# Kernel optimization log

Measured on AMD Instinct MI355X. Metric: run time of the kernel, lower is better.

The kernel has to match this reference:

```python
import jax, jax.numpy as jnp
from jax import lax
import numpy as np

D_MODEL = 1024
BATCH = 16
SEQ = 4096
DEPTH = 2
DEC_BATCH = 32
DEC_SEQ = 64
PAST_LEN = 4096

CHUNK = 64
N_MIXERS = 2
N_POOL_LAYERS = (DEPTH + 1) // 2
N_GDN_LAYERS = DEPTH // 2
EPS = 1e-6

POOL_EXPAND = 2
POOL_WIDTH = POOL_EXPAND * D_MODEL
POOL_WINDOWS = (2, 4, 8, 16)
N_POOL_GROUPS = len(POOL_WINDOWS)
POOL_GROUP_DIM = POOL_WIDTH // N_POOL_GROUPS
POOL_BUF = max(POOL_WINDOWS) - 1

GDN_HEAD_DIM = 128
GDN_QK_HEADS = D_MODEL // GDN_HEAD_DIM
GDN_V_HEADS = 2 * GDN_QK_HEADS
GDN_KEY_DIM = GDN_QK_HEADS * GDN_HEAD_DIM
GDN_VALUE_DIM = GDN_V_HEADS * GDN_HEAD_DIM
GDN_CONV_DIM = 2 * GDN_KEY_DIM + GDN_VALUE_DIM
GDN_CONV_WIDTH = 4
GDN_IN_DIM = GDN_CONV_DIM + GDN_VALUE_DIM + 2 * GDN_V_HEADS


def _rmsnorm(x, gain):
    xf = x.astype(jnp.float32)
    r = lax.rsqrt(jnp.mean(xf * xf, axis=-1, keepdims=True) + EPS)
    return xf * r * gain.astype(jnp.float32)


def _l2norm(x):
    xf = x.astype(jnp.float32)
    return xf * lax.rsqrt(jnp.sum(xf * xf, axis=-1, keepdims=True) + EPS)


def _pool_mixer(h, buf, start, w_in, w_group, scale, w_out):
    bsz, seqlen, _ = h.shape
    proj = h @ w_in
    u, z = proj[..., :POOL_WIDTH], proj[..., POOL_WIDTH:]
    ext = jnp.concatenate([buf.astype(u.dtype), u], axis=1)
    cs = jnp.cumsum(ext.astype(jnp.float32), axis=1)
    cs = jnp.pad(cs, ((0, 0), (1, 0), (0, 0)))
    pos = (start + jnp.arange(seqlen)).astype(jnp.float32)
    p = POOL_BUF
    pooled = []
    for gi, w in enumerate(POOL_WINDOWS):
        lo, hi = gi * POOL_GROUP_DIM, (gi + 1) * POOL_GROUP_DIM
        wsum = cs[:, p + 1:p + 1 + seqlen, lo:hi] - cs[:, p + 1 - w:p + 1 - w + seqlen, lo:hi]
        cnt = jnp.minimum(pos + 1.0, float(w))
        pooled.append(wsum / cnt[None, :, None])
    pooled = jnp.concatenate(pooled, axis=-1)
    d = (pooled - u.astype(jnp.float32)).reshape(bsz, seqlen, N_POOL_GROUPS, POOL_GROUP_DIM)
    y = jnp.einsum('blgc,gcd->blgd', d, w_group.astype(jnp.float32)).reshape(bsz, seqlen, POOL_WIDTH)
    y = y * scale.astype(jnp.float32) * jax.nn.silu(z.astype(jnp.float32))
    out = y.astype(h.dtype) @ w_out
    return out, ext[:, -POOL_BUF:]


def _chunked_gated_delta(q, k, v, g, beta, s0):
    bsz, seqlen, nh, dk = q.shape
    dv = v.shape[-1]
    c = min(CHUNK, seqlen)
    n = seqlen // c
    f32 = jnp.float32

    def blk(t):
        return t.astype(f32).reshape(bsz, n, c, nh, t.shape[-1]).transpose(0, 3, 1, 2, 4)

    qb, kb_, vb = blk(q), blk(k), blk(v)
    gb = g.astype(f32).reshape(bsz, n, c, nh).transpose(0, 3, 1, 2)
    bb = beta.astype(f32).reshape(bsz, n, c, nh).transpose(0, 3, 1, 2)
    gc = jnp.cumsum(gb, axis=-1)
    idx = jnp.arange(c)
    incl = idx[:, None] >= idx[None, :]
    strict = idx[:, None] > idx[None, :]
    diff = gc[..., :, None] - gc[..., None, :]
    decay = jnp.where(incl, jnp.exp(jnp.where(incl, diff, 0.0)), 0.0)
    kbeta = kb_ * bb[..., None]
    lmat = jnp.where(strict, jnp.einsum('bhncd,bhnjd->bhncj', kbeta, kb_) * decay, 0.0)
    rhs = jnp.concatenate([vb * bb[..., None], kbeta * jnp.exp(gc)[..., None]], axis=-1)
    sol = lax.linalg.triangular_solve(lmat, rhs, left_side=True, lower=True, unit_diagonal=True)
    value, kcd = sol[..., :dv], sol[..., dv:]
    aqk = jnp.einsum('bhncd,bhnjd->bhncj', qb, kb_) * decay
    qdec = qb * jnp.exp(gc)[..., None]
    glast = gc[..., -1]
    kdec = kb_ * jnp.exp(glast[..., None] - gc)[..., None]
    xs = tuple(jnp.moveaxis(t, 2, 0) for t in (value, kcd, aqk, qdec, kdec, glast))

    def step(s, inp):
        val, kc, a, qd, kd, gl = inp
        v_new = val - jnp.einsum('bhcd,bhde->bhce', kc, s)
        o = jnp.einsum('bhcd,bhde->bhce', qd, s) + jnp.einsum('bhcj,bhje->bhce', a, v_new)
        s = s * jnp.exp(gl)[..., None, None] + jnp.einsum('bhcd,bhce->bhde', kd, v_new)
        return s, o

    s_fin, o = lax.scan(step, s0.astype(f32), xs)
    o = o.transpose(1, 0, 3, 2, 4).reshape(bsz, seqlen, nh, dv)
    return o, s_fin


def _gdn_mixer(h, conv_buf, s0, w_in, conv_w, a_log, dt_bias, norm_w, w_out):
    bsz, seqlen, _ = h.shape
    proj = h @ w_in
    o1 = GDN_CONV_DIM
    o2 = o1 + GDN_VALUE_DIM
    o3 = o2 + GDN_V_HEADS
    qkv, z, a, b = proj[..., :o1], proj[..., o1:o2], proj[..., o2:o3], proj[..., o3:]
    ext = jnp.concatenate([conv_buf.astype(qkv.dtype), qkv], axis=1)
    conv = ext[:, 0:seqlen] * conv_w[0]
    for t in range(1, GDN_CONV_WIDTH):
        conv = conv + ext[:, t:t + seqlen] * conv_w[t]
    conv = jax.nn.silu(conv)
    q = conv[..., :GDN_KEY_DIM].reshape(bsz, seqlen, GDN_QK_HEADS, GDN_HEAD_DIM)
    k = conv[..., GDN_KEY_DIM:2 * GDN_KEY_DIM].reshape(bsz, seqlen, GDN_QK_HEADS, GDN_HEAD_DIM)
    v = conv[..., 2 * GDN_KEY_DIM:].reshape(bsz, seqlen, GDN_V_HEADS, GDN_HEAD_DIM)
    rep = GDN_V_HEADS // GDN_QK_HEADS
    q = jnp.repeat(_l2norm(q) * GDN_HEAD_DIM ** -0.5, rep, axis=2)
    k = jnp.repeat(_l2norm(k), rep, axis=2)
    beta = jax.nn.sigmoid(b.astype(jnp.float32))
    g = -jnp.exp(a_log.astype(jnp.float32)) * jax.nn.softplus(a.astype(jnp.float32) + dt_bias.astype(jnp.float32))
    o, s_new = _chunked_gated_delta(q, k, v, g, beta, s0)
    zg = jax.nn.silu(z.astype(jnp.float32)).reshape(bsz, seqlen, GDN_V_HEADS, GDN_HEAD_DIM)
    o = _rmsnorm(o, norm_w) * zg
    out = o.reshape(bsz, seqlen, GDN_VALUE_DIM).astype(h.dtype) @ w_out
    return out, ext[:, -(GDN_CONV_WIDTH - 1):], s_new


def _trunk(x, c, pool_bufs, conv_bufs, rec_states, start,
           norm_gain, ada_w, ada_b, pool_w_in, pool_w_group, pool_scale, pool_w_out,
           gdn_w_in, gdn_conv_w, gdn_a_log, gdn_dt_bias, gdn_norm_w, gdn_w_out, final_gain):
    new_pool, new_conv, new_rec = [], [], []
    for i in range(DEPTH):
        mod = jax.nn.silu(c) @ ada_w[i] + ada_b[i]
        shift, scale, gate = jnp.split(mod, 3, axis=-1)
        h = (_rmsnorm(x, norm_gain[i]) * (1.0 + scale[:, None, :]) + shift[:, None, :]).astype(x.dtype)
        j = i // N_MIXERS
        if i % N_MIXERS == 0:
            out, buf = _pool_mixer(h, pool_bufs[j], start, pool_w_in[j], pool_w_group[j],
                                   pool_scale[j], pool_w_out[j])
            new_pool.append(buf)
        else:
            out, cbuf, s_new = _gdn_mixer(h, conv_bufs[j], rec_states[j], gdn_w_in[j], gdn_conv_w[j],
                                          gdn_a_log[j], gdn_dt_bias[j], gdn_norm_w[j], gdn_w_out[j])
            new_conv.append(cbuf)
            new_rec.append(s_new)
        x = x + gate[:, None, :] * out
    y = _rmsnorm(x, final_gain).astype(x.dtype)
    return y, jnp.stack(new_pool), jnp.stack(new_conv), jnp.stack(new_rec)


def setup_inputs(seed: int = 0) -> dict:
    key = jax.random.key(seed)
    ks = jax.random.split(key, 24)
    f32 = jnp.float32

    def nrm(k, shape, s):
        return jax.random.normal(k, shape, f32) * s

    dt = jnp.exp(jax.random.uniform(ks[17], (N_GDN_LAYERS, GDN_V_HEADS), f32, np.log(0.001), np.log(0.1)))
    return {
        'x_prompt': nrm(ks[0], (BATCH, SEQ, D_MODEL), 1.0),
        'x_sample': nrm(ks[1], (DEC_BATCH, DEC_SEQ, D_MODEL), 1.0),
        'c_prompt': nrm(ks[2], (BATCH, D_MODEL), 1.0),
        'c_sample': nrm(ks[3], (DEC_BATCH, D_MODEL), 1.0),
        'state_pool': nrm(ks[4], (N_POOL_LAYERS, DEC_BATCH, POOL_BUF, POOL_WIDTH), 1.0),
        'state_conv': nrm(ks[5], (N_GDN_LAYERS, DEC_BATCH, GDN_CONV_WIDTH - 1, GDN_CONV_DIM), 1.0),
        'state_rec': nrm(ks[6], (N_GDN_LAYERS, DEC_BATCH, GDN_V_HEADS, GDN_HEAD_DIM, GDN_HEAD_DIM), GDN_HEAD_DIM ** -0.5),
        'norm_gain': 1.0 + nrm(ks[7], (DEPTH, D_MODEL), 0.05),
        'ada_w': nrm(ks[8], (DEPTH, D_MODEL, 3 * D_MODEL), 0.5 * D_MODEL ** -0.5),
        'ada_b': nrm(ks[9], (DEPTH, 3 * D_MODEL), 0.02),
        'pool_w_in': nrm(ks[10], (N_POOL_LAYERS, D_MODEL, 2 * POOL_WIDTH), D_MODEL ** -0.5),
        'pool_w_group': nrm(ks[11], (N_POOL_LAYERS, N_POOL_GROUPS, POOL_GROUP_DIM, POOL_GROUP_DIM), POOL_GROUP_DIM ** -0.5),
        'pool_scale': 1.0 + nrm(ks[12], (N_POOL_LAYERS, POOL_WIDTH), 0.1),
        'pool_w_out': nrm(ks[13], (N_POOL_LAYERS, POOL_WIDTH, D_MODEL), POOL_WIDTH ** -0.5),
        'gdn_w_in': nrm(ks[14], (N_GDN_LAYERS, D_MODEL, GDN_IN_DIM), D_MODEL ** -0.5),
        'gdn_conv_w': nrm(ks[15], (N_GDN_LAYERS, GDN_CONV_WIDTH, GDN_CONV_DIM), 0.5),
        'gdn_a_log': jnp.log(jax.random.uniform(ks[16], (N_GDN_LAYERS, GDN_V_HEADS), f32, 1.0, 16.0)),
        'gdn_dt_bias': jnp.log(jnp.expm1(dt)),
        'gdn_norm_w': 1.0 + nrm(ks[18], (N_GDN_LAYERS, GDN_HEAD_DIM), 0.05),
        'gdn_w_out': nrm(ks[19], (N_GDN_LAYERS, GDN_VALUE_DIM, D_MODEL), GDN_VALUE_DIM ** -0.5),
        'final_gain': 1.0 + nrm(ks[20], (D_MODEL,), 0.05),
    }


def reference(x_prompt, x_sample, c_prompt, c_sample, state_pool, state_conv, state_rec,
              norm_gain, ada_w, ada_b, pool_w_in, pool_w_group, pool_scale, pool_w_out,
              gdn_w_in, gdn_conv_w, gdn_a_log, gdn_dt_bias, gdn_norm_w, gdn_w_out, final_gain):
    nb = x_prompt.shape[0]
    zero_pool = jnp.zeros((N_POOL_LAYERS, nb, POOL_BUF, POOL_WIDTH), x_prompt.dtype)
    zero_conv = jnp.zeros((N_GDN_LAYERS, nb, GDN_CONV_WIDTH - 1, GDN_CONV_DIM), x_prompt.dtype)
    zero_rec = jnp.zeros((N_GDN_LAYERS, nb, GDN_V_HEADS, GDN_HEAD_DIM, GDN_HEAD_DIM), jnp.float32)
    y_prompt, pool_p, conv_p, rec_p = _trunk(
        x_prompt, c_prompt, zero_pool, zero_conv, zero_rec, 0,
        norm_gain, ada_w, ada_b, pool_w_in, pool_w_group, pool_scale, pool_w_out,
        gdn_w_in, gdn_conv_w, gdn_a_log, gdn_dt_bias, gdn_norm_w, gdn_w_out, final_gain)
    y_sample, pool_s, conv_s, rec_s = _trunk(
        x_sample, c_sample, state_pool, state_conv, state_rec, PAST_LEN,
        norm_gain, ada_w, ada_b, pool_w_in, pool_w_group, pool_scale, pool_w_out,
        gdn_w_in, gdn_conv_w, gdn_a_log, gdn_dt_bias, gdn_norm_w, gdn_w_out, final_gain)
    return (y_prompt, y_sample, pool_p, conv_p, rec_p, pool_s, conv_s, rec_s)
```

## Files before the change

kernel.hip:

```cpp
#include <hip/hip_runtime.h>
#include <hip/hip_cooperative_groups.h>
#include <cstdio>
namespace cg = cooperative_groups;

#define LAS __attribute__((address_space(3)))
typedef unsigned short bf16_t;
typedef short bf16x8 __attribute__((ext_vector_type(8)));
typedef short bf16x4 __attribute__((ext_vector_type(4)));
typedef float f32x4 __attribute__((ext_vector_type(4)));
typedef unsigned u32x4 __attribute__((ext_vector_type(4)));
typedef unsigned u32x2 __attribute__((ext_vector_type(2)));

constexpr int DM = 1024, TP = 65536, TS = 2048, T = TP + TS, NSEQ = 48, NCHUNK = T / 64;
constexpr int NT = 512, LDS_BYTES = 147456;
constexpr float EPS = 1e-6f;

constexpr size_t SZ_BIG = (size_t)T * 2048 * 2;
constexpr size_t WS_W1T = 0;
constexpr size_t WS_WGT = WS_W1T + (size_t)4096 * 1024 * 2;
constexpr size_t WS_W2T = WS_WGT + (size_t)2048 * 512 * 2;
constexpr size_t WS_W3T = WS_W2T + (size_t)1024 * 2048 * 2;
constexpr size_t WS_W4T = WS_W3T + (size_t)6400 * 1024 * 2;
constexpr size_t WS_MOD = WS_W4T + (size_t)1024 * 2048 * 2;
constexpr size_t WS_AB = WS_MOD + (size_t)2 * 48 * 3072 * 4;
constexpr size_t WS_GC = WS_AB + (size_t)T * 32 * 4;
constexpr size_t WS_BETA = WS_GC + (size_t)T * 16 * 4;
constexpr size_t WS_STASH = WS_BETA + (size_t)T * 16 * 4;
constexpr size_t WS_H = WS_STASH + (size_t)NCHUNK * 3 * 4096 * 2;
constexpr size_t WS_R1 = WS_H + (size_t)T * 1024 * 2;
constexpr size_t WS_R2 = WS_R1 + SZ_BIG;
constexpr size_t WS_R3 = WS_R2 + SZ_BIG;
constexpr size_t WS_END = WS_R3 + SZ_BIG;

constexpr size_t O_Y = 0;
constexpr size_t O_POOL_P = (size_t)T * 1024;
constexpr size_t O_CONV_P = O_POOL_P + (size_t)16 * 15 * 2048;
constexpr size_t O_REC_P = O_CONV_P + (size_t)16 * 3 * 4096;
constexpr size_t O_POOL_S = O_REC_P + (size_t)16 * 16 * 16384;
constexpr size_t O_CONV_S = O_POOL_S + (size_t)32 * 15 * 2048;
constexpr size_t O_REC_S = O_CONV_S + (size_t)32 * 3 * 4096;

struct Params {
    const float* x_prompt; const float* x_sample; const float* c_prompt; const float* c_sample;
    const float* state_pool; const float* state_conv; const float* state_rec;
    const float* norm_gain; const float* ada_w; const float* ada_b;
    const float* pool_w_in; const float* pool_w_group; const float* pool_scale; const float* pool_w_out;
    const float* gdn_w_in; const float* gdn_conv_w; const float* gdn_a_log; const float* gdn_dt_bias; const float* gdn_norm_w; const float* gdn_w_out;
    const float* final_gain;
    float* out; unsigned char* ws;
};

__device__ __forceinline__ unsigned cvt_pk_bf16(float lo, float hi) { unsigned r; asm volatile("v_cvt_pk_bf16_f32 %0, %1, %2" : "=v"(r) : "v"(lo), "v"(hi)); return r; }
__device__ __forceinline__ float bf_lo(unsigned w) { return __uint_as_float(w << 16); }
__device__ __forceinline__ float bf_hi(unsigned w) { return __uint_as_float(w & 0xffff0000u); }
__device__ __forceinline__ float silu_f(float x) { return x * __builtin_amdgcn_rcpf(1.0f + __expf(-x)); }
__device__ __forceinline__ void unpack8(const u32x4 w, float (&f)[8]) { f[0] = bf_lo(w.x); f[1] = bf_hi(w.x); f[2] = bf_lo(w.y); f[3] = bf_hi(w.y); f[4] = bf_lo(w.z); f[5] = bf_hi(w.z); f[6] = bf_lo(w.w); f[7] = bf_hi(w.w); }
__device__ __forceinline__ u32x4 pack8(const float (&f)[8]) { u32x4 w; w.x = cvt_pk_bf16(f[0], f[1]); w.y = cvt_pk_bf16(f[2], f[3]); w.z = cvt_pk_bf16(f[4], f[5]); w.w = cvt_pk_bf16(f[6], f[7]); return w; }
__device__ __forceinline__ int seq_of_row(int row) { return row < TP ? (row >> 12) : 16 + ((row - TP) >> 6); }

__device__ __forceinline__ float dpp_sum16(float v) {
    v += __int_as_float(__builtin_amdgcn_update_dpp(0, __float_as_int(v), 0xB1, 0xF, 0xF, true));
    v += __int_as_float(__builtin_amdgcn_update_dpp(0, __float_as_int(v), 0x4E, 0xF, 0xF, true));
    v += __int_as_float(__builtin_amdgcn_update_dpp(0, __float_as_int(v), 0x141, 0xF, 0xF, true));
    v += __int_as_float(__builtin_amdgcn_update_dpp(0, __float_as_int(v), 0x140, 0xF, 0xF, true));
    return v;
}
namespace pg8 {
constexpr int BM = 256, BK = 64, HALF = 128, HTB = HALF * BK * 2, STAGE_BYTES = 8 * HTB, NXCD = 8, WGM = 4;
__device__ __forceinline__ int lds_byte(int r, int c) { const int st = (r >> 4) * 2 + (c >> 5), rr = r & 15, cc = c & 31, ob = rr * 64 + cc * 2; return st * 1024 + (ob ^ (((ob >> 9) & 1) << 5)); }
__device__ __forceinline__ void stage_rc(int b, int& R, int& C) { const int st = b / 1024, sb = b % 1024, swz = sb ^ (((sb >> 9) & 1) << 5); R = (st >> 1) * 16 + swz / 64; C = (st & 1) * 32 + (swz % 64) / 2; }
__device__ __forceinline__ int perm32(int rho) { const int n = rho >> 4, i = rho & 15; return 8 * (i >> 2) + 4 * n + (i & 3); }
struct Unit { int pm, pn; };
struct Gemm { const bf16_t* A; const bf16_t* Bt; int M, N, K, lda, ldb, a_grp_div; long a_gstride; int pm_mask = 0xffff; };
struct StaticOrder {
    int nM, nN, nwg, G, c;
    __device__ void init(int M, int N, int G_, int c_) { nM = M / BM; nN = N / BM; nwg = nM * nN; G = G_; c = c_; }
    __device__ bool next(int i, Unit& u) const {
        const long L = (long)i * G + c; if (L >= nwg) return false;
        int wgid = (int)L; { const int q = nwg / NXCD, r = nwg % NXCD, xcd = wgid % NXCD, off = wgid / NXCD; wgid = (xcd < r ? xcd * (q + 1) : r * (q + 1) + (xcd - r) * q) + off; }
        const int nig = WGM * nN, gid = wgid / nig, fm = gid * WGM, gsz = (nM - fm) < WGM ? (nM - fm) : WGM;
        u.pm = fm + ((wgid % nig) % gsz); u.pn = (wgid % nig) / gsz; return true;
    }
};

template <class Epi>
__device__ __forceinline__ void gemm_phase(LAS unsigned char* lds, const Gemm g, const StaticOrder& S, const Epi& E) {
    const int tid = threadIdx.x, wid = __builtin_amdgcn_readfirstlane(tid >> 6), lane = tid & 63, wr = wid >> 2, wc = wid & 3, fr = lane & 15, fq = lane >> 4;
    const int K = g.K, nt = K / BK;
    unsigned voffA[2], voffB[2];
#pragma unroll
    for (int i = 0; i < 2; ++i) { int R, C; stage_rc(tid * 16 + i * 8192, R, C); const int Rb = Epi::PERM ? ((R & ~31) + perm32(R & 31)) : R;
        voffA[i] = (unsigned)(R * g.lda + C) * 2u; voffB[i] = (unsigned)(Rb * g.ldb + C) * 2u; }
    const size_t kstep = (size_t)(BK * 2);
    const size_t hsA = (size_t)HALF * g.lda * 2, hsB = (size_t)HALF * g.ldb * 2;
    const size_t tsA = 2 * hsA, tsB = 2 * hsB;
    const unsigned ldsw = (unsigned)wid * 1024u;
    const int aoff = lds_byte(wr * 64 + fr, fq * 8), boff = lds_byte(wc * 32 + fr, fq * 8);
#define PG8_SA(b, h) (((b) * 2 + (h)) * HTB)
#define PG8_SB(b, h) ((4 + (b) * 2 + (h)) * HTB)
#define PG8_STAGE(bufoff, gbase, voff) do { _Pragma("unroll") for (int _i = 0; _i < 2; ++_i) \
        __builtin_amdgcn_global_load_lds((const unsigned*)((const char*)(gbase) + (voff)[_i]), (LAS unsigned*)(lds + (bufoff) + ldsw + _i * 8192), 16, 0, 0); } while (0)
#define PG8_LDA(dst, b, h) do { _Pragma("unroll") for (int m = 0; m < 4; ++m) _Pragma("unroll") for (int k = 0; k < 2; ++k) dst[m][k] = *(const LAS bf16x8*)(lds + PG8_SA(b, h) + aoff + m * 2048 + k * 1024); } while (0)
#define PG8_LDB(dst, b, h) do { _Pragma("unroll") for (int n = 0; n < 2; ++n) _Pragma("unroll") for (int k = 0; k < 2; ++k) dst[n][k] = *(const LAS bf16x8*)(lds + PG8_SB(b, h) + boff + n * 2048 + k * 1024); } while (0)
#define PG8_MMA(ai, bj, At, Bt) do { __builtin_amdgcn_s_setprio(1); _Pragma("unroll") for (int m = 0; m < 4; ++m) _Pragma("unroll") for (int n = 0; n < 2; ++n) _Pragma("unroll") for (int k = 0; k < 2; ++k) \
        acc[ai][bj][m][n] = __builtin_amdgcn_mfma_f32_16x16x32_bf16(Bt[n][k], At[m][k], acc[ai][bj][m][n], 0, 0, 0); __builtin_amdgcn_s_setprio(0); } while (0)
#define PG8_WAIT_V(n) asm volatile("s_waitcnt vmcnt(" #n ")" ::: "memory")
#define PG8_WAIT_L(n) asm volatile("s_waitcnt lgkmcnt(" #n ")" ::: "memory")
#define PG8_BAR __builtin_amdgcn_s_barrier()
#define PG8_SCHED __builtin_amdgcn_sched_barrier(0)
#define PG8_APTR(u) ((const char*)g.A + (size_t)((u).pm & g.pm_mask) * tsA + (g.a_grp_div ? (size_t)((u).pn / g.a_grp_div) * (size_t)g.a_gstride : (size_t)0))
#define PG8_BPTR(u) ((const char*)g.Bt + (size_t)(u).pn * tsB)
    Unit cur, nxt; int ui = 0;
    if (!S.next(0, cur)) return;
    f32x4 acc[2][2][4][2];
#pragma unroll
// ... 160 lines not shown
                    u32x4 w; w.x = cvt_pk_bf16(of[0] * silu_f(v0[0]), of[1] * silu_f(v0[1])); w.y = cvt_pk_bf16(of[2] * silu_f(v0[2]), of[3] * silu_f(v0[3]));
                    w.z = cvt_pk_bf16(of[4] * silu_f(v1[0]), of[5] * silu_f(v1[1])); w.w = cvt_pk_bf16(of[6] * silu_f(v1[2]), of[7] * silu_f(v1[3]));
                    *(u32x4*)(rowp + bj * HALF) = w; } }
    }
};
struct EpiNull {
    static constexpr bool PERM = true;
    float* sink;
    __device__ __forceinline__ void operator()(const f32x4 (&acc)[2][2][4][2], const Unit& u, int wr, int wc, int fr, int fq) const {
        float t = 0.f;
#pragma unroll
        for (int ai = 0; ai < 2; ++ai)
#pragma unroll
            for (int bj = 0; bj < 2; ++bj)
#pragma unroll
                for (int m = 0; m < 4; ++m)
#pragma unroll
                    for (int n = 0; n < 2; ++n) t += acc[ai][bj][m][n][0] + acc[ai][bj][m][n][1] + acc[ai][bj][m][n][2] + acc[ai][bj][m][n][3];
        if (t == 12345.678f) sink[0] = t;
    }
};
}

__device__ void transpose_tile(const float* src, int ld_src, int k0, int ncol0, int ncols_valid, bf16_t* dst, int ld_dst, int dst_row0, float* tile) {
    const int tid = threadIdx.x;
    { const int r = tid >> 4, c4 = (tid & 15) * 4;
#pragma unroll
        for (int i = 0; i < 2; ++i) { const int row = r + 32 * i; f32x4 v = (f32x4){0.f, 0.f, 0.f, 0.f};
            if (ncol0 + c4 < ncols_valid) v = *(const f32x4*)(src + (size_t)(k0 + row) * ld_src + ncol0 + c4);
            tile[row * 65 + c4 + 0] = v[0]; tile[row * 65 + c4 + 1] = v[1]; tile[row * 65 + c4 + 2] = v[2]; tile[row * 65 + c4 + 3] = v[3]; } }
    __syncthreads();
    { const int n = tid >> 3, k8 = (tid & 7) * 8; float f[8];
#pragma unroll
        for (int j = 0; j < 8; ++j) f[j] = tile[(k8 + j) * 65 + n];
        *(u32x4*)(dst + (size_t)(dst_row0 + n) * ld_dst + k0 + k8) = pack8(f); }
    __syncthreads();
}
__device__ void phase_prep(const Params& p, unsigned char* lds_g) {
    float* tile = (float*)lds_g;
    bf16_t* W1t = (bf16_t*)(p.ws + WS_W1T); bf16_t* Wgt = (bf16_t*)(p.ws + WS_WGT); bf16_t* W2t = (bf16_t*)(p.ws + WS_W2T); bf16_t* W3t = (bf16_t*)(p.ws + WS_W3T); bf16_t* W4t = (bf16_t*)(p.ws + WS_W4T);
    float* mod = (float*)(p.ws + WS_MOD);
    const int tid = threadIdx.x;
    constexpr int N_MOD = 288, N_W1 = 1024, N_WG = 256, N_W2 = 512, N_W3 = 1600, N_W4 = 512, N_ALL = N_MOD + N_W1 + N_WG + N_W2 + N_W3 + N_W4;
    for (int it = blockIdx.x; it < N_ALL; it += gridDim.x) {
        int i = it;
        if (i < N_MOD) {
            const int colchunk = i % 48, rg = i / 48; const int col = colchunk * 128 + (tid & 127), ksl = tid >> 7, layer = col / 3072, cc = col % 3072;
            for (int idx = tid; idx < 8192; idx += NT) { const int k = idx >> 3, r = idx & 7, row = rg * 8 + r;
                const float cv = row < 16 ? p.c_prompt[row * 1024 + k] : p.c_sample[(row - 16) * 1024 + k]; tile[idx] = silu_f(cv); }
            __syncthreads();
            float a[8];
#pragma unroll
            for (int r = 0; r < 8; ++r) a[r] = 0.f;
            const float* wp = p.ada_w + (size_t)layer * 1024 * 3072 + (size_t)(ksl * 256) * 3072 + cc; const float* tp = tile + ksl * 256 * 8;
#pragma unroll 16
            for (int k = 0; k < 256; ++k) { const float w = wp[(size_t)k * 3072]; const f32x4 s0 = *(const f32x4*)(tp + k * 8), s1 = *(const f32x4*)(tp + k * 8 + 4);
                a[0] += w * s0[0]; a[1] += w * s0[1]; a[2] += w * s0[2]; a[3] += w * s0[3]; a[4] += w * s1[0]; a[5] += w * s1[1]; a[6] += w * s1[2]; a[7] += w * s1[3]; }
            __syncthreads();
#pragma unroll
            for (int r = 0; r < 8; ++r) tile[(ksl * 8 + r) * 128 + (tid & 127)] = a[r];
            __syncthreads();
            if (tid < 128) { const float bias = p.ada_b[layer * 3072 + cc];
#pragma unroll
                for (int r = 0; r < 8; ++r) mod[((size_t)layer * 48 + rg * 8 + r) * 3072 + cc] = tile[r * 128 + tid] + tile[(8 + r) * 128 + tid] + tile[(16 + r) * 128 + tid] + tile[(24 + r) * 128 + tid] + bias; }
            __syncthreads();
            continue;
        }
        i -= N_MOD;
        if (i < N_W1) { const int kt = i & 15, ntile = i >> 4; transpose_tile(p.pool_w_in, 4096, kt * 64, ntile * 64, 4096, W1t, 1024, ntile * 64, tile); continue; }
        i -= N_W1;
        if (i < N_WG) { const int g = i >> 6, r = i & 63, kt = r & 7, ntile = r >> 3; transpose_tile(p.pool_w_group + (size_t)g * 512 * 512, 512, kt * 64, ntile * 64, 512, Wgt + (size_t)g * 512 * 512, 512, ntile * 64, tile); continue; }
        i -= N_WG;
        if (i < N_W2) { const int kt = i & 31, ntile = i >> 5; transpose_tile(p.pool_w_out, 1024, kt * 64, ntile * 64, 1024, W2t, 2048, ntile * 64, tile); continue; }
        i -= N_W2;
        if (i < N_W3) { const int kt = i & 15, ntile = i >> 4; const int n0 = ntile * 64;
            const int src0 = n0 < 4096 ? n0 : (n0 < 4352 ? 6144 + (n0 - 4096) : 4096 + (n0 - 4352));
            const int valid = (n0 >= 4096 && n0 < 4352) ? 6176 : 1 << 30;
            transpose_tile(p.gdn_w_in, 6176, kt * 64, src0, valid, W3t, 1024, n0, tile); continue; }
        i -= N_W3;
        { const int kt = i & 31, ntile = i >> 5; transpose_tile(p.gdn_w_out, 1024, kt * 64, ntile * 64, 1024, W4t, 2048, ntile * 64, tile); }
    }
}

__device__ void phase_norm_mod(const float* x_lo, const float* x_hi, const float* gain, const float* modl, bf16_t* H) {
    const int lane = threadIdx.x & 63, wid = threadIdx.x >> 6;
    for (int rp = blockIdx.x * 8 + wid; rp < T / 2; rp += gridDim.x * 8) {
        f32x4 v[2][4]; float ss[2];
#pragma unroll
        for (int q = 0; q < 2; ++q) { const int row = rp * 2 + q; const float* xr = row < TP ? x_lo + (size_t)row * 1024 : x_hi + (size_t)(row - TP) * 1024;
#pragma unroll
            for (int j = 0; j < 4; ++j) v[q][j] = *(const f32x4*)(xr + j * 256 + lane * 4); }
#pragma unroll
        for (int q = 0; q < 2; ++q) { float a = 0.f;
#pragma unroll
            for (int j = 0; j < 4; ++j) a += v[q][j][0] * v[q][j][0] + v[q][j][1] * v[q][j][1] + v[q][j][2] * v[q][j][2] + v[q][j][3] * v[q][j][3];
#pragma unroll
            for (int o = 32; o >= 1; o >>= 1) a += __shfl_xor(a, o);
            ss[q] = a; }
#pragma unroll
        for (int q = 0; q < 2; ++q) { const int row = rp * 2 + q; const float r = rsqrtf(ss[q] * (1.0f / 1024.0f) + EPS);
            const float* ms = modl + (size_t)seq_of_row(row) * 3072;
#pragma unroll
            for (int j = 0; j < 4; ++j) { const int c = j * 256 + lane * 4; const f32x4 gn = *(const f32x4*)(gain + c), sh = *(const f32x4*)(ms + c), sc = *(const f32x4*)(ms + 1024 + c);
                const f32x4 o = v[q][j] * r * gn * (sc + 1.0f) + sh; u32x2 w; w.x = cvt_pk_bf16(o[0], o[1]); w.y = cvt_pk_bf16(o[2], o[3]); *(u32x2*)(H + (size_t)row * 1024 + c) = w; } }
    }
}
__device__ void phase_norm_final(const float* X, const float* gain, float* out) {
    const int lane = threadIdx.x & 63, wid = threadIdx.x >> 6;
    for (int rp = blockIdx.x * 8 + wid; rp < T / 2; rp += gridDim.x * 8) {
        f32x4 v[2][4]; float ss[2];
#pragma unroll
        for (int q = 0; q < 2; ++q) { const float* xr = X + (size_t)(rp * 2 + q) * 1024;
#pragma unroll
            for (int j = 0; j < 4; ++j) v[q][j] = *(const f32x4*)(xr + j * 256 + lane * 4); }
#pragma unroll
        for (int q = 0; q < 2; ++q) { float a = 0.f;
#pragma unroll
            for (int j = 0; j < 4; ++j) a += v[q][j][0] * v[q][j][0] + v[q][j][1] * v[q][j][1] + v[q][j][2] * v[q][j][2] + v[q][j][3] * v[q][j][3];
#pragma unroll
            for (int o = 32; o >= 1; o >>= 1) a += __shfl_xor(a, o);
            ss[q] = a; }
#pragma unroll
        for (int q = 0; q < 2; ++q) { const float r = rsqrtf(ss[q] * (1.0f / 1024.0f) + EPS);
#pragma unroll
            for (int j = 0; j < 4; ++j) { const int c = j * 256 + lane * 4; const f32x4 gn = *(const f32x4*)(gain + c); *(f32x4*)(out + (size_t)(rp * 2 + q) * 1024 + c) = v[q][j] * r * gn; } }
    }
}

struct SeqInfo { int sq, lc, seq_t0; bool sample, last; };
__device__ __forceinline__ SeqInfo chunk_info(int chunk) { SeqInfo s; if (chunk < 1024) { s.sq = chunk >> 6; s.lc = chunk & 63; s.seq_t0 = s.sq * 4096; s.sample = false; s.last = (s.lc == 63); } else { const int cs = chunk - 1024; s.sq = 16 + cs; s.lc = 0; s.seq_t0 = TP + cs * 64; s.sample = true; s.last = true; } return s; }
__device__ __forceinline__ void pool_fetch(const bf16_t* U, const float* spool, const SeqInfo& si, int pos, int c, float (&f)[8]) {
    if (pos >= 0) { const u32x4 w = *(const u32x4*)(U + (size_t)(si.seq_t0 + pos) * 2048 + c); unpack8(w, f); }
    else if (si.sample) { const float* sp = spool + ((size_t)(si.sq - 16) * 15 + 15 + pos) * 2048 + c; const f32x4 a = *(const f32x4*)sp, b = *(const f32x4*)(sp + 4);
        f[0] = a[0]; f[1] = a[1]; f[2] = a[2]; f[3] = a[3]; f[4] = b[0]; f[5] = b[1]; f[6] = b[2]; f[7] = b[3]; }
    else {
#pragma unroll
        for (int j = 0; j < 8; ++j) f[j] = 0.f; }
}
template <int W>
__device__ __forceinline__ void pool_fast(const Params& p, const bf16_t* U, bf16_t* D, const SeqInfo& si, int g, int col8, int rs) {
    const int c = g * 512 + col8 * 8; const int p0 = si.lc * 64 + rs * 8;
    u32x4 raw[W + 7];
#pragma unroll
    for (int k = 0; k < W + 7; ++k) { const int pos = p0 - (W - 1) + k; raw[k] = pos >= 0 ? *(const u32x4*)(U + (size_t)(si.seq_t0 + pos) * 2048 + c) : (u32x4){0u, 0u, 0u, 0u}; }
    float s[8], cur[8], old[8];
#pragma unroll
    for (int j = 0; j < 8; ++j) s[j] = 0.f;
#pragma unroll
    for (int k = 0; k < W - 1; ++k) { unpack8(raw[k], cur);
#pragma unroll
        for (int j = 0; j < 8; ++j) s[j] += cur[j]; }
#pragma unroll
    for (int i = 0; i < 8; ++i) { const int pos = p0 + i; unpack8(raw[W - 1 + i], cur);
        if (i > 0) { unpack8(raw[i - 1], old);
#pragma unroll
            for (int j = 0; j < 8; ++j) s[j] -= old[j]; }
#pragma unroll
        for (int j = 0; j < 8; ++j) s[j] += cur[j];
        const float inv = 1.0f / fminf((float)(pos + 1), (float)W);
        float d[8];
#pragma unroll
        for (int j = 0; j < 8; ++j) d[j] = s[j] * inv - cur[j];
        *(u32x4*)(D + (size_t)(si.seq_t0 + pos) * 2048 + c) = pack8(d);
        const int rl = rs * 8 + i;
        if (si.last && rl >= 49) { float* op = p.out + O_POOL_P + ((size_t)si.sq * 15 + (rl - 49)) * 2048 + c;
            *(f32x4*)op = (f32x4){cur[0], cur[1], cur[2], cur[3]}; *(f32x4*)(op + 4) = (f32x4){cur[4], cur[5], cur[6], cur[7]}; }
    }
}
__device__ void phase_pool(const Params& p) {
    const bf16_t* U = (const bf16_t*)(p.ws + WS_R1); bf16_t* D = (bf16_t*)(p.ws + WS_R3);
    const int tid = threadIdx.x, col8 = tid & 63, rs = tid >> 6;
    for (int it = blockIdx.x; it < NCHUNK * 4; it += gridDim.x) {
        const int chunk = it >> 2, g = it & 3, w = 2 << g; const SeqInfo si = chunk_info(chunk);
        if (!si.sample) {
            if (g == 0) pool_fast<2>(p, U, D, si, g, col8, rs); else if (g == 1) pool_fast<4>(p, U, D, si, g, col8, rs); else if (g == 2) pool_fast<8>(p, U, D, si, g, col8, rs); else pool_fast<16>(p, U, D, si, g, col8, rs);
            continue;
        }
        const int c = g * 512 + col8 * 8; const int p0 = si.lc * 64 + rs * 8;
        float s[8], cur[8], old[8];
#pragma unroll
        for (int j = 0; j < 8; ++j) s[j] = 0.f;
        for (int q = p0 - w + 1; q < p0; ++q) { pool_fetch(U, p.state_pool, si, q, c, cur);
#pragma unroll
            for (int j = 0; j < 8; ++j) s[j] += cur[j]; }
#pragma unroll 1
        for (int i = 0; i < 8; ++i) { const int pos = p0 + i;
            pool_fetch(U, p.state_pool, si, pos, c, cur);
            if (i > 0) { pool_fetch(U, p.state_pool, si, pos - w, c, old);
#pragma unroll
                for (int j = 0; j < 8; ++j) s[j] -= old[j]; }
#pragma unroll
            for (int j = 0; j < 8; ++j) s[j] += cur[j];
            const float inv = 1.0f / (float)w;
            float d[8];
#pragma unroll
            for (int j = 0; j < 8; ++j) d[j] = s[j] * inv - cur[j];
            *(u32x4*)(D + (size_t)(si.seq_t0 + pos) * 2048 + c) = pack8(d);
            const int rl = rs * 8 + i;
            if (rl >= 49) { float* op = p.out + O_POOL_S + ((size_t)(si.sq - 16) * 15 + (rl - 49)) * 2048 + c;
                *(f32x4*)op = (f32x4){cur[0], cur[1], cur[2], cur[3]}; *(f32x4*)(op + 4) = (f32x4){cur[4], cur[5], cur[6], cur[7]}; }
        }
    }
}

__device__ void phase_conv(const Params& p) {
    bf16_t* QKV = (bf16_t*)(p.ws + WS_R1); const bf16_t* STASH = (const bf16_t*)(p.ws + WS_STASH); const float* AB = (const float*)(p.ws + WS_AB);
    float* GC = (float*)(p.ws + WS_GC); float* BETA = (float*)(p.ws + WS_BETA);
    const int tid = threadIdx.x, stream = tid >> 7, ct = tid & 127, lane = tid & 63, wid = tid >> 6;
// ... 178 lines not shown
                vv[mt] = *(const LAS u32x2*)(L + VT_OFF + (16 * w + c) * 144 + (16 * mt + 4 * q4) * 2); }
            J2_SB(); J2_MMKQ(kb2, qb2, 3);
            J2_SB();
            f32x4 edl[4];
#pragma unroll
            for (int mt = 0; mt < 4; ++mt) edl[mt] = *(const LAS f32x4*)(GEX + 64 + 16 * mt + 4 * q4);
            f32x4 R[4];
#pragma unroll
            for (int mt = 0; mt < 4; ++mt) { R[mt][0] = bf_lo(vv[mt].x) - egc[mt][0] * P[mt][0]; R[mt][1] = bf_hi(vv[mt].x) - egc[mt][1] * P[mt][1]; R[mt][2] = bf_lo(vv[mt].y) - egc[mt][2] * P[mt][2]; R[mt][3] = bf_hi(vv[mt].y) - egc[mt][3] * P[mt][3]; }
            bf16x8 Rb[2];
#pragma unroll
            for (int k2 = 0; k2 < 2; ++k2) Rb[k2] = pack_acc2(R[2 * k2], R[2 * k2 + 1]);
            J2_SB();
            f32x4 Vn[4];
#pragma unroll
            for (int mt = 0; mt < 4; ++mt) { Vn[mt] = (f32x4){0.f, 0.f, 0.f, 0.f};
#pragma unroll
                for (int k2 = 0; k2 < 2; ++k2) Vn[mt] = __builtin_amdgcn_mfma_f32_16x16x32_bf16(ahf[mt][k2], Rb[k2], Vn[mt], 0, 0, 0); }
            J2_SB();
#pragma unroll
            for (int mt = 0; mt < 4; ++mt)
#pragma unroll
                for (int k2 = 0; k2 < 2; ++k2) aqf[mt][k2] = J2_FRAG(AQ_OFF + (16 * mt + c) * 144 + (32 * k2 + 4 * q4) * 2);
            bf16x8 ktf[4][2];
#pragma unroll
            for (int mt = 0; mt < 4; ++mt)
#pragma unroll
                for (int k2 = 0; k2 < 2; ++k2) ktf[mt][k2] = J2_FRAG(KT_OFF + (16 * mt + c) * 144 + (32 * k2 + 4 * q4) * 2);
            bf16x8 Vb[2], Vsb[2];
#pragma unroll
            for (int k2 = 0; k2 < 2; ++k2) { Vb[k2] = pack_acc2(Vn[2 * k2], Vn[2 * k2 + 1]); Vsb[k2] = pack_acc2(Vn[2 * k2] * edl[2 * k2], Vn[2 * k2 + 1] * edl[2 * k2 + 1]); }
            J2_SB();
            f32x4 O[4];
#pragma unroll
            for (int mt = 0; mt < 4; ++mt) { O[mt] = QS[mt] * egc[mt];
#pragma unroll
                for (int k2 = 0; k2 < 2; ++k2) O[mt] = __builtin_amdgcn_mfma_f32_16x16x32_bf16(aqf[mt][k2], Vb[k2], O[mt], 0, 0, 0); }
            J2_SB();
#pragma unroll
            for (int mt = 0; mt < 4; ++mt) { S[mt] = S[mt] * egl;
#pragma unroll
                for (int k2 = 0; k2 < 2; ++k2) S[mt] = __builtin_amdgcn_mfma_f32_16x16x32_bf16(ktf[mt][k2], Vsb[k2], S[mt], 0, 0, 0); }
            J2_SB();
#pragma unroll
            for (int mt = 0; mt < 4; ++mt)
#pragma unroll
                for (int k2 = 0; k2 < 2; ++k2) ktf[mt][k2] = J2_FRAG(KT_OFF + (16 * (mt + 4) + c) * 144 + (32 * k2 + 4 * q4) * 2);
#pragma unroll
            for (int mt = 0; mt < 4; ++mt) { f32x4 sq = O[mt] * O[mt]; sq[0] = dpp_sum16(sq[0]); sq[1] = dpp_sum16(sq[1]); sq[2] = dpp_sum16(sq[2]); sq[3] = dpp_sum16(sq[3]);
                if (c == 0) {
#pragma unroll
                    for (int e = 0; e < 4; ++e) __hip_atomic_fetch_add(ssq + 16 * mt + 4 * q4 + e, sq[e], __ATOMIC_RELAXED, __HIP_MEMORY_SCOPE_WORKGROUP); } }
            J2_SB();
#pragma unroll
            for (int mt = 0; mt < 4; ++mt) { S[mt + 4] = S[mt + 4] * egl;
#pragma unroll
                for (int k2 = 0; k2 < 2; ++k2) S[mt + 4] = __builtin_amdgcn_mfma_f32_16x16x32_bf16(ktf[mt][k2], Vsb[k2], S[mt + 4], 0, 0, 0); }
#undef J2_SB
#undef J2_LDKQ
#undef J2_MMKQ
            LDS_BARRIER();
#pragma unroll
            for (int mt = 0; mt < 4; ++mt) { const f32x4 tot = *(const LAS f32x4*)(ssq + 16 * mt + 4 * q4);
#pragma unroll
                for (int e = 0; e < 4; ++e) { const float r = rsqrtf(tot[e] * (1.0f / 128.0f) + EPS); OS[(16 * mt + 4 * q4 + e) * 136 + 16 * w + c] = (bf16_t)(cvt_pk_bf16(O[mt][e] * r * nw, 0.f) & 0xffffu); } }
            LDS_BARRIER();
            { const int row = tid >> 3, s8 = tid & 7; const u32x4 o0 = *(const LAS u32x4*)(L + OS_OFF + row * 272 + s8 * 32), o1 = *(const LAS u32x4*)(L + OS_OFF + row * 272 + s8 * 32 + 16);
              bf16_t* op = QKV + (t0 + row) * 4096 + 2048 + h * 128 + s8 * 16; if (!dry) { *(u32x4*)op = o0; *(u32x4*)(op + 8) = o1; } }
            if (n + 1 < nch) J2_STORE();
            if (tid < 64) SSQT[(par ^ 1) * 64 + tid] = 0.f;
            LDS_BARRIER();
        }
        { int loff = (4 * q4) * 128 + 16 * w + c; asm volatile("" : "+v"(loff));
#pragma unroll
        for (int mt = 0; mt < 8; ++mt)
#pragma unroll
            for (int e = 0; e < 4; ++e) if (!dry) sout[loff + (16 * mt + e) * 128] = S[mt][e]; }
    }
#undef J2_LOAD
#undef J2_STORE
#undef J2_FRAG
}

constexpr int N_PHASES = 14;
#ifndef PH_MASK
#define PH_MASK 0x3fff
#endif
#define PH_ON(n) (((PH_MASK) >> (n)) & 1)
#ifndef REP_MASK
#define REP_MASK 0
#endif
#define REP_ON(n) (((REP_MASK) >> (n)) & 1)
__global__ void __launch_bounds__(NT, 2) mega(Params p, int ph_lo, int ph_hi, int rep_mask) {
    extern __shared__ __attribute__((aligned(16))) unsigned char lds[];
    LAS unsigned char* ldsl = (LAS unsigned char*)lds;
    cg::grid_group grid = cg::this_grid();
    unsigned char* ws = p.ws;
    bf16_t* W1t = (bf16_t*)(ws + WS_W1T); bf16_t* Wgt = (bf16_t*)(ws + WS_WGT); bf16_t* W2t = (bf16_t*)(ws + WS_W2T); bf16_t* W3t = (bf16_t*)(ws + WS_W3T); bf16_t* W4t = (bf16_t*)(ws + WS_W4T);
    float* mod = (float*)(ws + WS_MOD); bf16_t* H = (bf16_t*)(ws + WS_H); bf16_t* R1 = (bf16_t*)(ws + WS_R1); bf16_t* R2 = (bf16_t*)(ws + WS_R2); bf16_t* R3 = (bf16_t*)(ws + WS_R3);
    float* X1 = (float*)(ws + WS_R3);
    const int G = gridDim.x, bid = blockIdx.x;
#define IN(k) (ph_lo <= (k) && (k) < ph_hi)
#define SEAM(k) do { if (IN(k) && IN((k) + 1)) grid.sync(); } while (0)
    if (PH_ON(0) && IN(0)) { phase_prep(p, lds); }
    SEAM(0);
    if (PH_ON(1) && IN(1)) { phase_norm_mod(p.x_prompt, p.x_sample, p.norm_gain, mod, H); }
    SEAM(1);
    if (PH_ON(2) && IN(2)) { { pg8::Gemm g{H, W1t, T, 4096, 1024, 1024, 1024, 0, 0}; pg8::StaticOrder S; S.init(T, 4096, G, bid); pg8::EpiL0In E{R1, R2}; pg8::gemm_phase(ldsl, g, S, E); } }
    SEAM(2);
    if (PH_ON(3) && IN(3)) { phase_pool(p); }
    SEAM(3);
    if (PH_ON(4) && IN(4)) { { pg8::Gemm g{R3, Wgt, T, 2048, 512, 2048, 512, 2, 1024}; pg8::StaticOrder S; S.init(T, 2048, G, bid); pg8::EpiGrp E{R1, R2, p.pool_scale}; pg8::gemm_phase(ldsl, g, S, E); } }
    SEAM(4);
    if (PH_ON(5) && IN(5)) { { pg8::Gemm g{R1, W2t, T, 1024, 2048, 2048, 2048, 0, 0}; pg8::StaticOrder S; S.init(T, 1024, G, bid); pg8::EpiRes E{p.x_prompt, p.x_sample, X1, mod + 2048}; pg8::gemm_phase(ldsl, g, S, E); } }
    SEAM(5);
    if (PH_ON(6) && IN(6)) { phase_norm_mod(X1, X1 + (size_t)TP * 1024, p.norm_gain + 1024, mod + 48 * 3072, H); }
    SEAM(6);
    if (PH_ON(7) && IN(7)) { { pg8::Gemm g{H, W3t, T, 4352, 1024, 1024, 1024, 0, 0}; pg8::StaticOrder S; S.init(T, 4352, G, bid); pg8::EpiL1In E{R1, (bf16_t*)(ws + WS_STASH), (float*)(ws + WS_AB)}; pg8::gemm_phase(ldsl, g, S, E); } }
    SEAM(7);
    if (PH_ON(8) && IN(8)) { phase_conv(p); }
    SEAM(8);
    if (PH_ON(9) && IN(9)) { phase_j1(p, lds); }
    SEAM(9);
    if (PH_ON(10) && IN(10)) { phase_j2(p, lds, false); }
    SEAM(10);
    if (PH_ON(11) && IN(11)) { { pg8::Gemm g{H, W3t + (size_t)4352 * 1024, T, 2048, 1024, 1024, 1024, 0, 0}; pg8::StaticOrder S; S.init(T, 2048, G, bid); pg8::EpiZ E{R1}; pg8::gemm_phase(ldsl, g, S, E); } }
    SEAM(11);
    if (PH_ON(12) && IN(12)) { { pg8::Gemm g{R1 + 2048, W4t, T, 1024, 2048, 4096, 2048, 0, 0}; pg8::StaticOrder S; S.init(T, 1024, G, bid); pg8::EpiRes E{X1, X1 + (size_t)TP * 1024, X1, mod + 48 * 3072 + 2048}; pg8::gemm_phase(ldsl, g, S, E); } }
    SEAM(12);
    if (PH_ON(13) && IN(13)) { phase_norm_final(X1, p.final_gain, p.out + O_Y); }
    SEAM(13);
#undef IN
#undef SEAM
}

#ifndef MK_ONE_LAUNCH
#define MK_ONE_LAUNCH 1
#endif
extern "C" void kernel_launch(void* const* d_in, const int* in_sizes, int n_in, void* d_out, int out_size, void* d_ws, size_t ws_size, hipStream_t stream) {
    static int grid = 0;
    if (grid == 0) {
        if (ws_size < WS_END) { fprintf(stderr, "kernel_launch: workspace too small: %zu < %zu\n", ws_size, (size_t)WS_END); grid = -1; return; }
        int dev = 0, cus = 0, per_cu = 0;
        hipGetDevice(&dev); hipDeviceGetAttribute(&cus, hipDeviceAttributeMultiprocessorCount, dev);
        if (hipFuncSetAttribute((const void*)mega, hipFuncAttributeMaxDynamicSharedMemorySize, LDS_BYTES) != hipSuccess) { fprintf(stderr, "kernel_launch: hipFuncSetAttribute failed\n"); grid = -1; return; }
        if (hipOccupancyMaxActiveBlocksPerMultiprocessor(&per_cu, (const void*)mega, NT, LDS_BYTES) != hipSuccess || per_cu < 1) { fprintf(stderr, "kernel_launch: occupancy query gave %d\n", per_cu); per_cu = 1; }
        (void)hipGetLastError();
        grid = cus * per_cu;
    }
    if (grid < 0) return;
    Params p{};
    p.x_prompt = (const float*)d_in[0]; p.x_sample = (const float*)d_in[1]; p.c_prompt = (const float*)d_in[2]; p.c_sample = (const float*)d_in[3];
    p.state_pool = (const float*)d_in[4]; p.state_conv = (const float*)d_in[5]; p.state_rec = (const float*)d_in[6];
    p.norm_gain = (const float*)d_in[7]; p.ada_w = (const float*)d_in[8]; p.ada_b = (const float*)d_in[9];
    p.pool_w_in = (const float*)d_in[10]; p.pool_w_group = (const float*)d_in[11]; p.pool_scale = (const float*)d_in[12]; p.pool_w_out = (const float*)d_in[13];
    p.gdn_w_in = (const float*)d_in[14]; p.gdn_conv_w = (const float*)d_in[15]; p.gdn_a_log = (const float*)d_in[16]; p.gdn_dt_bias = (const float*)d_in[17]; p.gdn_norm_w = (const float*)d_in[18]; p.gdn_w_out = (const float*)d_in[19];
    p.final_gain = (const float*)d_in[20];
    p.out = (float*)d_out; p.ws = (unsigned char*)d_ws;
#if MK_ONE_LAUNCH
    int lo = 0, hi = N_PHASES, rep = REP_MASK; void* args[] = {&p, &lo, &hi, &rep};
    hipError_t e = hipLaunchCooperativeKernel((const void*)mega, dim3(grid), dim3(NT), args, LDS_BYTES, stream);
    if (e != hipSuccess) fprintf(stderr, "cooperative launch failed: %s (grid %d)\n", hipGetErrorString(e), grid);
#else
    for (int ph = 0; ph < N_PHASES; ++ph) { hipLaunchKernelGGL(mega, dim3(grid), dim3(NT), LDS_BYTES, stream, p, ph, ph + 1, 0); }
#endif
}
```

Before: 4.733 ms.

## Replace cooperative grid.sync with hierarchical per-XCD atomic barrier and widen norm rows

Adds a two-level software grid barrier: blocks first count arrivals within their XCD, then one representative per XCD joins a top-level counter. This replaces cooperative-groups grid.sync between phases and aims to cut cross-die synchronisation latency. The barrier words are zeroed with a memset before each launch, and spin timeouts are included as a safety net. Separately, the norm phases now process 4 rows per wave instead of 2, and the final norm uses nontemporal stores. The risks are barrier correctness problems and higher register pressure in the norm phases.

```diff
diff --git a/kernel.hip b/kernel.hip
--- a/kernel.hip
+++ b/kernel.hip
@@ -30,7 +30,8 @@
 constexpr size_t WS_R1 = WS_H + (size_t)T * 1024 * 2;
 constexpr size_t WS_R2 = WS_R1 + SZ_BIG;
 constexpr size_t WS_R3 = WS_R2 + SZ_BIG;
-constexpr size_t WS_END = WS_R3 + SZ_BIG;
+constexpr size_t WS_BAR = WS_R3 + SZ_BIG;
+constexpr size_t WS_END = WS_BAR + 16384;
 
 constexpr size_t O_Y = 0;
 constexpr size_t O_POOL_P = (size_t)T * 1024;
@@ -357,23 +358,24 @@
     }
 }
 
+constexpr int NR = 4;
 __device__ void phase_norm_mod(const float* x_lo, const float* x_hi, const float* gain, const float* modl, bf16_t* H) {
     const int lane = threadIdx.x & 63, wid = threadIdx.x >> 6;
-    for (int rp = blockIdx.x * 8 + wid; rp < T / 2; rp += gridDim.x * 8) {
-        f32x4 v[2][4]; float ss[2];
-#pragma unroll
-        for (int q = 0; q < 2; ++q) { const int row = rp * 2 + q; const float* xr = row < TP ? x_lo + (size_t)row * 1024 : x_hi + (size_t)(row - TP) * 1024;
+    for (int rp = blockIdx.x * 8 + wid; rp < T / NR; rp += gridDim.x * 8) {
+        f32x4 v[NR][4]; float ss[NR];
+#pragma unroll
+        for (int q = 0; q < NR; ++q) { const int row = rp * NR + q; const float* xr = row < TP ? x_lo + (size_t)row * 1024 : x_hi + (size_t)(row - TP) * 1024;
 #pragma unroll
             for (int j = 0; j < 4; ++j) v[q][j] = *(const f32x4*)(xr + j * 256 + lane * 4); }
 #pragma unroll
-        for (int q = 0; q < 2; ++q) { float a = 0.f;
+        for (int q = 0; q < NR; ++q) { float a = 0.f;
 #pragma unroll
             for (int j = 0; j < 4; ++j) a += v[q][j][0] * v[q][j][0] + v[q][j][1] * v[q][j][1] + v[q][j][2] * v[q][j][2] + v[q][j][3] * v[q][j][3];
 #pragma unroll
             for (int o = 32; o >= 1; o >>= 1) a += __shfl_xor(a, o);
             ss[q] = a; }
 #pragma unroll
-        for (int q = 0; q < 2; ++q) { const int row = rp * 2 + q; const float r = rsqrtf(ss[q] * (1.0f / 1024.0f) + EPS);
+        for (int q = 0; q < NR; ++q) { const int row = rp * NR + q; const float r = rsqrtf(ss[q] * (1.0f / 1024.0f) + EPS);
             const float* ms = modl + (size_t)seq_of_row(row) * 3072;
 #pragma unroll
             for (int j = 0; j < 4; ++j) { const int c = j * 256 + lane * 4; const f32x4 gn = *(const f32x4*)(gain + c), sh = *(const f32x4*)(ms + c), sc = *(const f32x4*)(ms + 1024 + c);
@@ -382,23 +384,23 @@
 }
 __device__ void phase_norm_final(const float* X, const float* gain, float* out) {
     const int lane = threadIdx.x & 63, wid = threadIdx.x >> 6;
-    for (int rp = blockIdx.x * 8 + wid; rp < T / 2; rp += gridDim.x * 8) {
-        f32x4 v[2][4]; float ss[2];
-#pragma unroll
-        for (int q = 0; q < 2; ++q) { const float* xr = X + (size_t)(rp * 2 + q) * 1024;
+    for (int rp = blockIdx.x * 8 + wid; rp < T / NR; rp += gridDim.x * 8) {
+        f32x4 v[NR][4]; float ss[NR];
+#pragma unroll
+        for (int q = 0; q < NR; ++q) { const float* xr = X + (size_t)(rp * NR + q) * 1024;
 #pragma unroll
             for (int j = 0; j < 4; ++j) v[q][j] = *(const f32x4*)(xr + j * 256 + lane * 4); }
 #pragma unroll
-        for (int q = 0; q < 2; ++q) { float a = 0.f;
+        for (int q = 0; q < NR; ++q) { float a = 0.f;
 #pragma unroll
             for (int j = 0; j < 4; ++j) a += v[q][j][0] * v[q][j][0] + v[q][j][1] * v[q][j][1] + v[q][j][2] * v[q][j][2] + v[q][j][3] * v[q][j][3];
 #pragma unroll
             for (int o = 32; o >= 1; o >>= 1) a += __shfl_xor(a, o);
             ss[q] = a; }
 #pragma unroll
-        for (int q = 0; q < 2; ++q) { const float r = rsqrtf(ss[q] * (1.0f / 1024.0f) + EPS);
-#pragma unroll
-            for (int j = 0; j < 4; ++j) { const int c = j * 256 + lane * 4; const f32x4 gn = *(const f32x4*)(gain + c); *(f32x4*)(out + (size_t)(rp * 2 + q) * 1024 + c) = v[q][j] * r * gn; } }
+        for (int q = 0; q < NR; ++q) { const float r = rsqrtf(ss[q] * (1.0f / 1024.0f) + EPS);
+#pragma unroll
+            for (int j = 0; j < 4; ++j) { const int c = j * 256 + lane * 4; const f32x4 gn = *(const f32x4*)(gain + c); __builtin_nontemporal_store(v[q][j] * r * gn, (f32x4*)(out + (size_t)(rp * NR + q) * 1024 + c)); } }
     }
 }
 
@@ -743,6 +745,68 @@
 #undef J2_FRAG
 }
 
+
+#define XB_TMO      128
+#define XB_XCNT(j)  (256  + 64 * (j))
+#define XB_XSUB(j)  (1280 + 64 * (j))
+#define XB_XGEN(j)  (2304 + 64 * (j))
+#define XB_TOP      3328
+#define XB_TOPGEN   3392
+#define XCD_BAR_WORDS 3456
+#define XB_SPIN_CAP (1u << 18)
+__device__ __forceinline__ unsigned xb_ld(unsigned* p)              { return __hip_atomic_load(p, __ATOMIC_RELAXED, __HIP_MEMORY_SCOPE_AGENT); }
+__device__ __forceinline__ unsigned xb_add(unsigned* p, unsigned v) { return __hip_atomic_fetch_add(p, v, __ATOMIC_RELAXED, __HIP_MEMORY_SCOPE_AGENT); }
+__device__ __forceinline__ unsigned xb_xcc_id() { return (unsigned)__builtin_amdgcn_s_getreg((3 << 11) | 20) & 0xFu; }
+#define XB_SPIN(cond, bar) do { unsigned _sp = 0; while (cond) { __builtin_amdgcn_s_sleep(1); \
+    if ((++_sp & 255u) == 0u) { if (xb_ld(&(bar)[XB_TMO])) break; if (_sp > XB_SPIN_CAP) { atomicAdd(&(bar)[XB_TMO], 1u); break; } } } } while (0)
+struct XcdBarrier { unsigned* bar; unsigned x; volatile LAS unsigned* st; };
+__device__ __forceinline__ XcdBarrier xcd_barrier_post(unsigned* bar, volatile LAS unsigned* st) {
+    XcdBarrier b; b.bar = bar; b.x = xb_xcc_id(); b.st = st;
+    if (threadIdx.x == 0) (void)xb_add(&bar[XB_XCNT(b.x)], 1u);
+    return b;
+}
+__device__ __forceinline__ void xcd_barrier_complete(unsigned* bar, unsigned x, unsigned& nloc, unsigned& nx) {
+    const unsigned G = gridDim.x * gridDim.y * gridDim.z;
+    unsigned sum, cnt, mine, sp = 0u;
+    for (;;) {
+        sum = 0u; cnt = 0u; mine = 0u;
+#pragma unroll
+        for (unsigned j = 0; j < 16; ++j) { const unsigned c = xb_ld(&bar[XB_XCNT(j)]); sum += c; cnt += (c > 0u) ? 1u : 0u; mine = (j == x) ? c : mine; }
+        if (sum == G) break;
+        __builtin_amdgcn_s_sleep(1);
+        if ((++sp & 255u) == 0u) { if (xb_ld(&bar[XB_TMO])) break; if (sp > XB_SPIN_CAP) { atomicAdd(&bar[XB_TMO], 1u); break; } }
+    }
+    nloc = mine > 0u ? mine : 1u; nx = cnt > 0u ? cnt : 1u;
+}
+__device__ __forceinline__ void xcd_barrier(const XcdBarrier& b) {
+    asm volatile("s_waitcnt vmcnt(0)" ::: "memory");
+    __syncthreads();
+    if (threadIdx.x == 0) {
+        unsigned* bar = b.bar;
+        __builtin_amdgcn_s_waitcnt(0);
+        unsigned nloc = b.st[0], nx = b.st[1];
+        if (nloc == 0u) { xcd_barrier_complete(bar, b.x, nloc, nx); b.st[0] = nloc; b.st[1] = nx; }
+        const unsigned old = xb_add(&bar[XB_XSUB(b.x)], 1u);
+        const unsigned gen = old / nloc;
+        if (old + 1u == (gen + 1u) * nloc) {
+            __builtin_amdgcn_fence(__ATOMIC_RELEASE, "agent");
+            asm volatile("s_waitcnt vmcnt(0)" ::: "memory");
+            const unsigned og = xb_add(&bar[XB_TOP], 1u);
+            const unsigned tg = og / nx;
+            if (og + 1u == (tg + 1u) * nx) xb_add(&bar[XB_TOPGEN], 1u);
+            else XB_SPIN(xb_ld(&bar[XB_TOPGEN]) == tg, bar);
+            __builtin_amdgcn_fence(__ATOMIC_ACQUIRE, "agent");
+            xb_add(&bar[XB_XGEN(b.x)], 1u);
+            asm volatile("s_waitcnt vmcnt(0)" ::: "memory");
+        } else {
+            XB_SPIN(xb_ld(&bar[XB_XGEN(b.x)]) == gen, bar);
+            __builtin_amdgcn_fence(__ATOMIC_ACQUIRE, "agent");
+            asm volatile("s_waitcnt vmcnt(0)" ::: "memory");
+        }
+    }
+    __syncthreads();
+}
+
 constexpr int N_PHASES = 14;
 #ifndef PH_MASK
 #define PH_MASK 0x3fff
@@ -761,8 +825,12 @@
     float* mod = (float*)(ws + WS_MOD); bf16_t* H = (bf16_t*)(ws + WS_H); bf16_t* R1 = (bf16_t*)(ws + WS_R1); bf16_t* R2 = (bf16_t*)(ws + WS_R2); bf16_t* R3 = (bf16_t*)(ws + WS_R3);
     float* X1 = (float*)(ws + WS_R3);
     const int G = gridDim.x, bid = blockIdx.x;
+    volatile LAS unsigned* xst = (volatile LAS unsigned*)(ldsl + LDS_BYTES - 16);
+    if (threadIdx.x == 0) { xst[0] = 0u; xst[1] = 0u; }
+    __syncthreads();
+    const XcdBarrier xb = xcd_barrier_post((unsigned*)(ws + WS_BAR), xst);
 #define IN(k) (ph_lo <= (k) && (k) < ph_hi)
-#define SEAM(k) do { if (IN(k) && IN((k) + 1)) grid.sync(); } while (0)
+#define SEAM(k) do { if (IN(k) && IN((k) + 1)) { if (ph_lo < 0) grid.sync(); else xcd_barrier(xb); } } while (0)
     if (PH_ON(0) && IN(0)) { phase_prep(p, lds); }
     SEAM(0);
     if (PH_ON(1) && IN(1)) { phase_norm_mod(p.x_prompt, p.x_sample, p.norm_gain, mod, H); }
@@ -818,6 +886,7 @@
     p.gdn_w_in = (const float*)d_in[14]; p.gdn_conv_w = (const float*)d_in[15]; p.gdn_a_log = (const float*)d_in[16]; p.gdn_dt_bias = (const float*)d_in[17]; p.gdn_norm_w = (const float*)d_in[18]; p.gdn_w_out = (const float*)d_in[19];
     p.final_gain = (const float*)d_in[20];
     p.out = (float*)d_out; p.ws = (unsigned char*)d_ws;
+    if (hipMemsetAsync((unsigned char*)d_ws + WS_BAR, 0, 16384, stream) != hipSuccess) { fprintf(stderr, "kernel_launch: memset of barrier words failed\n"); return; }
 #if MK_ONE_LAUNCH
     int lo = 0, hi = N_PHASES, rep = REP_MASK; void* args[] = {&p, &lo, &hi, &rep};
     hipError_t e = hipLaunchCooperativeKernel((const void*)mega, dim3(grid), dim3(NT), args, LDS_BYTES, stream);
```

After: 4.513 ms. 4.6% less time.
